# Kernel optimization log

Measured on AMD Instinct MI355X. Metric: run time of the kernel, lower is better.

The kernel has to match this reference:

```python
"""Hybrid Griffin-style decoder trunk: DEPTH layers, each = (adaLN-modulated pre-RMSNorm ->
parallel RG-LRU branch + stick-breaking attention branch, merged by per-channel sigmoid gates,
one output projection) followed by (adaLN-modulated pre-RMSNorm -> gated MLP with causal
depthwise conv between up-projection and activation).

Inputs:  x (BATCH, SEQ, D_MODEL) float32, c (BATCH, D_MODEL) float32, per-layer parameters
         stacked along a leading DEPTH axis.
Output:  (BATCH, SEQ, D_MODEL)
"""
import math
import jax, jax.numpy as jnp
from jax import lax
import numpy as np

D_MODEL = 1024
BATCH = 4
SEQ = 8192
DEPTH = 2

D_RNN = D_MODEL
RNN_HEADS = 8
RNN_BLOCK = D_RNN // RNN_HEADS
RNN_CONV = 4
RG_C = 8.0
ATT_HEADS = 8
HEAD_DIM = 128
ATT_WIDTH = ATT_HEADS * HEAD_DIM
Q_BLOCK = 128
D_FF = 3 * D_MODEL
FFN_CONV = 3
EPS = 1e-6
IN_SPLITS = (D_RNN, D_RNN, ATT_WIDTH, ATT_WIDTH, ATT_WIDTH, D_MODEL, D_MODEL)
D_IN = sum(IN_SPLITS)


def rmsnorm(x, g):
    x32 = x.astype(jnp.float32)
    y = x32 * lax.rsqrt(jnp.mean(x32 * x32, axis=-1, keepdims=True) + EPS)
    return (y * g.astype(jnp.float32)).astype(x.dtype)


def causal_dwconv(x, w, b):
    k_w = w.shape[0]
    s = x.shape[1]
    xp = jnp.pad(x, ((0, 0), (k_w - 1, 0), (0, 0)))
    out = b + w[0] * xp[:, 0:s]
    for k in range(1, k_w):
        out = out + w[k] * xp[:, k:k + s]
    return out


def rg_lru(x, wa, ba, wx, bx, lam):
    b_, s_, c_ = x.shape
    xh = x.reshape(b_, s_, RNN_HEADS, RNN_BLOCK)
    r = jax.nn.sigmoid(jnp.einsum('bshi,hij->bshj', xh, wa).reshape(b_, s_, c_) + ba)
    i = jax.nn.sigmoid(jnp.einsum('bshi,hij->bshj', xh, wx).reshape(b_, s_, c_) + bx)
    log_a = -RG_C * r.astype(jnp.float32) * jax.nn.softplus(-lam.astype(jnp.float32))
    a = jnp.exp(log_a)
    mult = jnp.sqrt(-jnp.expm1(2.0 * log_a))
    u = mult * (i * x).astype(jnp.float32)

    def step(h, inp):
        a_t, u_t = inp
        h = a_t * h + u_t
        return h, h

    h0 = jnp.zeros((b_, c_), jnp.float32)
    _, hs = lax.scan(step, h0, (jnp.swapaxes(a, 0, 1), jnp.swapaxes(u, 0, 1)))
    return jnp.swapaxes(hs, 0, 1).astype(x.dtype)


def head_rmsnorm(x, g):
    return rmsnorm(x, g)


def stick_breaking_attention(q, k, v):
    b_, s_, h_, d_ = q.shape
    nb = s_ // Q_BLOCK
    scale = 1.0 / math.sqrt(d_)
    kh = jnp.transpose(k, (0, 2, 1, 3))
    vh = jnp.transpose(v, (0, 2, 1, 3))
    qb = jnp.transpose(q.reshape(b_, nb, Q_BLOCK, h_, d_), (1, 0, 3, 2, 4))
    key_pos = jnp.arange(s_)

    def one_block(args):
        q_blk, blk = args
        q_pos = blk * Q_BLOCK + jnp.arange(Q_BLOCK)
        mask = key_pos[None, :] < q_pos[:, None]
        z = jnp.einsum('bhqd,bhkd->bhqk', q_blk, kh).astype(jnp.float32) * scale
        log_beta = jax.nn.log_sigmoid(z)
        log_1mb = jnp.where(mask, log_beta - z, 0.0)
        suffix = lax.cumsum(log_1mb, axis=3, reverse=True) - log_1mb
        attn = jnp.where(mask, jnp.exp(log_beta + suffix), 0.0)
        return jnp.einsum('bhqk,bhkd->bhqd', attn.astype(v.dtype), vh)

    out = lax.map(one_block, (qb, jnp.arange(nb)))
    return jnp.transpose(out, (1, 0, 3, 2, 4)).reshape(b_, s_, h_ * d_)


def setup_inputs(seed: int = 0) -> dict:
    key = jax.random.key(seed)
    ks = jax.random.split(key, 24)
    n = jax.random.normal
    L, D = DEPTH, D_MODEL
    u = jax.random.uniform(ks[10], (L, D_RNN), minval=0.9, maxval=0.999)
    a0 = u ** (1.0 / RG_C)
    lam = jnp.log(a0) - jnp.log1p(-a0)
    return {
        "x": n(ks[0], (BATCH, SEQ, D), jnp.float32),
        "c": n(ks[1], (BATCH, D), jnp.float32),
        "ada_w": n(ks[2], (L, D, 6 * D), jnp.float32) * (0.5 * D ** -0.5),
        "ada_b": n(ks[3], (L, 6 * D), jnp.float32) * 0.01,
        "norm1_g": 1.0 + 0.05 * n(ks[4], (L, D), jnp.float32),
        "w_in": n(ks[5], (L, D, D_IN), jnp.float32) * D ** -0.5,
        "conv_w": n(ks[6], (L, RNN_CONV, D_RNN), jnp.float32) * RNN_CONV ** -0.5,
        "conv_b": n(ks[7], (L, D_RNN), jnp.float32) * 0.01,
        "rg_wa": n(ks[8], (L, RNN_HEADS, RNN_BLOCK, RNN_BLOCK), jnp.float32) * RNN_BLOCK ** -0.5,
        "rg_ba": n(ks[9], (L, D_RNN), jnp.float32) * 0.01,
        "rg_wx": n(ks[11], (L, RNN_HEADS, RNN_BLOCK, RNN_BLOCK), jnp.float32) * RNN_BLOCK ** -0.5,
        "rg_bx": n(ks[12], (L, D_RNN), jnp.float32) * 0.01,
        "rg_lambda": lam.astype(jnp.float32),
        "q_norm_g": 1.0 + 0.05 * n(ks[13], (L, HEAD_DIM), jnp.float32),
        "k_norm_g": 1.0 + 0.05 * n(ks[14], (L, HEAD_DIM), jnp.float32),
        "w_out": n(ks[15], (L, D, D), jnp.float32) * D ** -0.5,
        "norm2_g": 1.0 + 0.05 * n(ks[16], (L, D), jnp.float32),
        "ffn_up": n(ks[17], (L, D, 2 * D_FF), jnp.float32) * D ** -0.5,
        "ffn_conv_w": n(ks[18], (L, FFN_CONV, 2 * D_FF), jnp.float32) * FFN_CONV ** -0.5,
        "ffn_conv_b": n(ks[19], (L, 2 * D_FF), jnp.float32) * 0.01,
        "ffn_down": n(ks[20], (L, D_FF, D), jnp.float32) * D_FF ** -0.5,
    }


def reference(x, c, ada_w, ada_b, norm1_g, w_in, conv_w, conv_b, rg_wa, rg_ba, rg_wx, rg_bx,
              rg_lambda, q_norm_g, k_norm_g, w_out, norm2_g, ffn_up, ffn_conv_w, ffn_conv_b,
              ffn_down):
    b_, s_, d_ = x.shape
    cuts = np.cumsum(IN_SPLITS)[:-1].tolist()
    for l in range(DEPTH):
        mod = c @ ada_w[l] + ada_b[l]
        sh1, sc1, gt1, sh2, sc2, gt2 = [m[:, None, :] for m in jnp.split(mod, 6, axis=-1)]

        h = rmsnorm(x, norm1_g[l]) * (1.0 + sc1) + sh1
        p = h @ w_in[l]
        xr, yr, q, k, v, ga, gb = jnp.split(p, cuts, axis=-1)

        xr = causal_dwconv(xr, conv_w[l], conv_b[l])
        y_a = rg_lru(xr, rg_wa[l], rg_ba[l], rg_wx[l], rg_bx[l], rg_lambda[l]) * jax.nn.gelu(yr)

        q = head_rmsnorm(q.reshape(b_, s_, ATT_HEADS, HEAD_DIM), q_norm_g[l])
        k = head_rmsnorm(k.reshape(b_, s_, ATT_HEADS, HEAD_DIM), k_norm_g[l])
        v = v.reshape(b_, s_, ATT_HEADS, HEAD_DIM)
        y_b = stick_breaking_attention(q, k, v)

        mix = jax.nn.sigmoid(ga) * y_a + jax.nn.sigmoid(gb) * y_b
        x = x + gt1 * (mix @ w_out[l])

        h2 = rmsnorm(x, norm2_g[l]) * (1.0 + sc2) + sh2
        up = causal_dwconv(h2 @ ffn_up[l], ffn_conv_w[l], ffn_conv_b[l])
        g_ff, v_ff = jnp.split(up, 2, axis=-1)
        x = x + gt2 * ((jax.nn.gelu(g_ff) * v_ff) @ ffn_down[l])
    return x
```

## Files before the change

kernel.hip:

```cpp
#include <hip/hip_runtime.h>
#include <hip/hip_cooperative_groups.h>
#include <cstdio>
#include <cstdint>
namespace cg = cooperative_groups;
__device__ __forceinline__ int opaque_tid(int wv) { int t; asm volatile("v_mbcnt_lo_u32_b32 %0, -1, 0\n\tv_mbcnt_hi_u32_b32 %0, -1, %0" : "=v"(t)); return t | (wv << 6); }
__device__ __forceinline__ int opaque_bid() { int t = blockIdx.x; asm volatile("" : "+s"(t)); return t; }
namespace pg8 {
#define PG8_LAS __attribute__((address_space(3)))
typedef unsigned short bf16_t;
typedef short bf16x8 __attribute__((ext_vector_type(8)));
typedef float f32x4 __attribute__((ext_vector_type(4)));
typedef unsigned u32x4 __attribute__((ext_vector_type(4)));
constexpr int BM = 256, BK = 64, HALF = 128, HTB = HALF * BK * 2  , STAGE_BYTES = 8 * HTB, NXCD = 8, WGM = 8;

__host__ __device__ __forceinline__ int lds_byte(int r, int c) { const int st = (r >> 4) * 2 + (c >> 5), rr = r & 15, cc = c & 31, ob = rr * 64 + cc * 2; return st * 1024 + (ob ^ (((ob >> 9) & 1) << 5)); }
__host__ __device__ __forceinline__ void stage_rc(int b, int& R, int& C) { const int st = b / 1024, sb = b % 1024, swz = sb ^ (((sb >> 9) & 1) << 5); R = (st >> 1) * 16 + swz / 64; C = (st & 1) * 32 + (swz % 64) / 2; }
__host__ __device__ __forceinline__ int perm32(int rho) { const int n = rho >> 4, i = rho & 15; return 8 * (i >> 2) + 4 * n + (i & 3); }

struct Unit { int pm, pn; };
struct Gemm { const bf16_t* A; const bf16_t* Bt; int M, N, K; };

struct StaticOrder {
    int nM, nN, nwg, G, c;
    __host__ __device__ void init(int M, int N, int G_, int c_) { nM = M / BM; nN = N / BM; nwg = nM * nN; G = G_; c = c_; }
// ... 125 lines not shown
#undef PG8_WAIT_L
#undef PG8_BAR
#undef PG8_SCHED
}
}
typedef pg8::bf16_t bf16_t;
typedef pg8::bf16x8 bf16x8;
typedef pg8::f32x4 f32x4;
typedef pg8::u32x4 u32x4;
typedef unsigned u32x2 __attribute__((ext_vector_type(2)));
#define LAS __attribute__((address_space(3)))

constexpr int DM = 1024, NB = 4, SEQ = 8192, MTOK = NB * SEQ, DIN = 7168, DFF = 3072, DFF2 = 6144, NL = 2;
constexpr int NTH = 512;
constexpr float EPS = 1e-6f;
constexpr int RT = 128, NT = SEQ / RT;
constexpr size_t WS_BAR = 0;
constexpr size_t WS_MOD = 16384;
constexpr size_t WS_GW = WS_MOD + (size_t)NL * NB * 6144 * 4;
constexpr size_t WS_SUM = WS_GW + (size_t)NL * 2 * 8 * 128 * 128 * 2;
constexpr size_t WS_HIN = WS_SUM + (size_t)NB * NT * 1024 * 2 * 4;
constexpr size_t WS_W = (WS_HIN + (size_t)NB * NT * 1024 * 4 + 4095) / 4096 * 4096;
constexpr size_t W_IN_E = (size_t)DIN * DM, W_OUT_E = (size_t)DM * DM, W_UP_E = (size_t)DFF2 * DM, W_DN_E = (size_t)DM * DFF, W_LAYER_E = W_IN_E + W_OUT_E + W_UP_E + W_DN_E;
constexpr size_t WS_XN = WS_W + NL * W_LAYER_E * 2;
constexpr size_t PBUF = (size_t)MTOK * DM * 2;
constexpr size_t WS_P = WS_XN + PBUF;
constexpr size_t WS_END = WS_P + 5 * PBUF;
constexpr size_t ACT_BYTES = (size_t)MTOK * DFF * 2;

__device__ __forceinline__ float bf2f(bf16_t b) { return __uint_as_float(((unsigned)b) << 16); }
__device__ __forceinline__ unsigned pk2(float lo, float hi) { unsigned r; asm volatile("v_cvt_pk_bf16_f32 %0, %1, %2" : "=v"(r) : "v"(lo), "v"(hi)); return r; }
__device__ __forceinline__ float bflo(unsigned w) { return __uint_as_float(w << 16); }
__device__ __forceinline__ float bfhi(unsigned w) { return __uint_as_float(w & 0xffff0000u); }
__device__ __forceinline__ float sigmoidf_(float x) { return __builtin_amdgcn_rcpf(1.0f + __expf(-x)); }
__device__ __forceinline__ float gelu_tanh(float x) { const float u = 1.5957691216057308f * (x + 0.044715f * x * x * x); return x * sigmoidf_(u); }

struct EpiSplit {
    static constexpr bool PERM = true, AFTER_DRAIN = false;
    bf16_t* base; size_t tstride; int modes; int skip3;
    __device__ __forceinline__ void operator()(const f32x4 (&acc)[2][2][4][2], const pg8::Unit& u, int wr, int wc, int fr, int fq) const {
        const int colt = u.pn * 256, t = colt >> 10; const int mode = (modes >> (4 * t)) & 15;
        bf16_t* o = base + (size_t)(t + ((skip3 && t == 3) ? 1 : 0)) * tstride; const int col0 = (colt & 1023) + wc * 32 + 8 * fq; const int row0 = u.pm * 256 + wr * 64 + fr;
#pragma unroll
        for (int ai = 0; ai < 2; ++ai)
#pragma unroll
            for (int m = 0; m < 4; ++m) { bf16_t* rowp = o + (size_t)(row0 + ai * 128 + m * 16) * DM + col0;
#pragma unroll
                for (int bj = 0; bj < 2; ++bj) { f32x4 v0 = acc[ai][bj][m][0], v1 = acc[ai][bj][m][1];
                    if (mode == 1) {
#pragma unroll
                        for (int j = 0; j < 4; ++j) { v0[j] = gelu_tanh(v0[j]); v1[j] = gelu_tanh(v1[j]); } }
                    else if (mode == 2) {
#pragma unroll
                        for (int j = 0; j < 4; ++j) { v0[j] = sigmoidf_(v0[j]); v1[j] = sigmoidf_(v1[j]); } }
                    u32x4 w; w.x = pk2(v0[0], v0[1]); w.y = pk2(v0[2], v0[3]); w.z = pk2(v1[0], v1[1]); w.w = pk2(v1[2], v1[3]);
                    *(u32x4*)(rowp + bj * 128) = w; } }
    }
};
struct EpiPlain {
    static constexpr bool PERM = true, AFTER_DRAIN = false;
    bf16_t* o; int ldc;
    __device__ __forceinline__ void operator()(const f32x4 (&acc)[2][2][4][2], const pg8::Unit& u, int wr, int wc, int fr, int fq) const {
        const int col0 = u.pn * 256 + wc * 32 + 8 * fq; const int row0 = u.pm * 256 + wr * 64 + fr;
#pragma unroll
        for (int ai = 0; ai < 2; ++ai)
#pragma unroll
// ... 169 lines not shown
    LAS float* t = (LAS float*)lds;
    const int tid = opaque_tid(wv); const int G = gridDim.x;
    int g = blockIdx.x; if (g >= NL * TILES_L) return;
    int mi, tile; tile_of(g, mi, tile); TMat m = tmat_of(a, mi);
    f32x4 v0, v1;
    { const int k0 = (tile / m.ntn) * 64, n0 = (tile % m.ntn) * 64; const float* p = m.W + (size_t)(k0 + (tid >> 4)) * m.N + n0 + (tid & 15) * 4; v0 = *(const f32x4*)p; v1 = *(const f32x4*)(p + (size_t)32 * m.N); }
    for (;;) {
        const int k0 = (tile / m.ntn) * 64, n0 = (tile % m.ntn) * 64; const TMat cm = m;
        { const int k = tid >> 4, n = (tid & 15) * 4;
          t[k * 65 + n] = v0[0]; t[k * 65 + n + 1] = v0[1]; t[k * 65 + n + 2] = v0[2]; t[k * 65 + n + 3] = v0[3];
          t[(k + 32) * 65 + n] = v1[0]; t[(k + 32) * 65 + n + 1] = v1[1]; t[(k + 32) * 65 + n + 2] = v1[2]; t[(k + 32) * 65 + n + 3] = v1[3]; }
        g += G; const bool more = g < NL * TILES_L;
        if (more) { tile_of(g, mi, tile); m = tmat_of(a, mi); const int k1 = (tile / m.ntn) * 64, n1 = (tile % m.ntn) * 64;
            const float* p = m.W + (size_t)(k1 + (tid >> 4)) * m.N + n1 + (tid & 15) * 4; v0 = *(const f32x4*)p; v1 = *(const f32x4*)(p + (size_t)32 * m.N); }
        __syncthreads();
        { const int n = tid >> 3, p = tid & 7; float v[8];
#pragma unroll
          for (int e = 0; e < 8; ++e) v[e] = t[(p * 8 + e) * 65 + n];
          u32x4 w; w.x = pk2(v[0], v[1]); w.y = pk2(v[2], v[3]); w.z = pk2(v[4], v[5]); w.w = pk2(v[6], v[7]);
          int nr = n0 + n; if (cm.rmode == 1) nr = nr < 2048 ? nr : (nr < 5120 ? nr + 2048 : nr - 3072);
          else if (cm.rmode == 2) nr = nr < DFF ? ((nr >> 7) * 256 + (nr & 127)) : (((nr - DFF) >> 7) * 256 + 128 + ((nr - DFF) & 127));
          *(u32x4*)(cm.Wt + (size_t)nr * cm.K + k0 + p * 8) = w; }
        __syncthreads();
        if (!more) break;
    }
}
__device__ void norm_phase(const float* __restrict__ x, const float* __restrict__ g, const float* __restrict__ modl  , int shk, int sck, bf16_t* __restrict__ xn, const int wv) {
    const int tid = opaque_tid(wv); const int w = tid >> 6, lane = tid & 63;
    for (int row = blockIdx.x * 8 + w; row < MTOK; row += gridDim.x * 8) {
        const int b = row / SEQ; const float* xr = x + (size_t)row * DM; f32x4 v[4]; float ss = 0.f;
#pragma unroll
        for (int i = 0; i < 4; ++i) { v[i] = *(const f32x4*)(xr + lane * 4 + 256 * i); ss += v[i][0] * v[i][0] + v[i][1] * v[i][1] + v[i][2] * v[i][2] + v[i][3] * v[i][3]; }
#pragma unroll
        for (int o = 32; o >= 1; o >>= 1) ss += __shfl_xor(ss, o);
        const float rstd = rsqrtf(ss * (1.0f / DM) + EPS);
        const float* sh = modl + (size_t)b * 6144 + shk * 1024; const float* sc = modl + (size_t)b * 6144 + sck * 1024;
#pragma unroll
        for (int i = 0; i < 4; ++i) { const int c = lane * 4 + 256 * i; const f32x4 gg = *(const f32x4*)(g + c), s1 = *(const f32x4*)(sc + c), s0 = *(const f32x4*)(sh + c);
            f32x4 y;
#pragma unroll
            for (int j = 0; j < 4; ++j) y[j] = v[i][j] * rstd * gg[j] * (1.0f + s1[j]) + s0[j];
            u32x2 o; o.x = pk2(y[0], y[1]); o.y = pk2(y[2], y[3]); *(u32x2*)(xn + (size_t)row * DM + c) = o; }
    }
}
constexpr int KP = 272, VP = 136;
constexpr float DEAD = 1e-30f;
__device__ void attn_phase(ArgsP a, int l, LAS unsigned char* lds, const int wv) {
    const int tid = opaque_tid(wv), w = __builtin_amdgcn_readfirstlane(tid >> 6), lane = tid & 63, fr = lane & 15, fq = lane >> 4;
    LAS unsigned char* Ks = lds; LAS unsigned char* Vt = lds + 64 * KP; LAS int* flags = (LAS int*)(lds + 64 * KP + 128 * VP);
    const bf16_t* Qb = (const bf16_t*)(a->ws + WS_P); bf16_t* Yb = (bf16_t*)(a->ws + WS_P + 3 * PBUF); const bf16_t* Kb = (const bf16_t*)(a->ws + WS_P + PBUF); const bf16_t* Vb = (const bf16_t*)(a->ws + WS_P + 2 * PBUF);
    const float* gq = a->in[13] + l * 128; const float* gk = a->in[14] + l * 128;
    const int sp = tid & 15, skp = tid >> 4;
    float gks[8];
#pragma unroll
    for (int e = 0; e < 8; ++e) gks[e] = gk[sp * 8 + e];
    const int nunits = NB * 8 * (SEQ / 256);
    for (int unit = blockIdx.x; unit < nunits; unit += gridDim.x) {
        const int qt = (SEQ / 256 - 1) - unit / (NB * 8), bh = unit % (NB * 8), b = bh >> 3, hh = bh & 7;
        const size_t rowbase = (size_t)b * SEQ; const int t0 = qt * 256, r0 = t0 + 32 * w;
        int kb = qt * 4 + 3;
        u32x4 kr[2], vr[2];
#pragma unroll
        for (int i = 0; i < 2; ++i) { const size_t grow = rowbase + kb * 64 + 2 * skp + i; kr[i] = *(const u32x4*)(Kb + grow * DM + hh * 128 + sp * 8); vr[i] = *(const u32x4*)(Vb + grow * DM + hh * 128 + sp * 8); }
        bf16x8 qf[2][4];
#pragma unroll
        for (int rb = 0; rb < 2; ++rb) {
            const bf16_t* qp = Qb + (rowbase + r0 + 16 * rb + fr) * DM + hh * 128 + 8 * fq; u32x4 raw[4]; float ss = 0.f;
#pragma unroll
            for (int ks = 0; ks < 4; ++ks) { raw[ks] = *(const u32x4*)(qp + 32 * ks);
#pragma unroll
                for (int j = 0; j < 4; ++j) { const float x0 = bflo(raw[ks][j]), x1 = bfhi(raw[ks][j]); ss += x0 * x0 + x1 * x1; } }
            ss += __shfl_xor(ss, 16); ss += __shfl_xor(ss, 32);
            const float rs = rsqrtf(ss * (1.0f / 128.0f) + EPS) * (0.08838834764831845f * 1.4426950408889634f);
#pragma unroll
            for (int ks = 0; ks < 4; ++ks) { u32x4 o;
#pragma unroll
                for (int j = 0; j < 4; ++j) { const int d = 32 * ks + 8 * fq + 2 * j; o[j] = pk2(bflo(raw[ks][j]) * rs * gq[d], bfhi(raw[ks][j]) * rs * gq[d + 1]); }
                qf[rb][ks] = __builtin_bit_cast(bf16x8, o); }
        }
        f32x4 O[2][8];
#pragma unroll
        for (int rb = 0; rb < 2; ++rb)
#pragma unroll
            for (int db = 0; db < 8; ++db) O[rb][db] = (f32x4){0.f, 0.f, 0.f, 0.f};
        float carry[2] = {1.f, 1.f};
        bool alive = true;
        for (;;) {
#pragma unroll
            for (int i = 0; i < 2; ++i) { float x[8]; float ss = 0.f;
#pragma unroll
                for (int j = 0; j < 4; ++j) { x[2 * j] = bflo(kr[i][j]); x[2 * j + 1] = bfhi(kr[i][j]); ss += x[2 * j] * x[2 * j] + x[2 * j + 1] * x[2 * j + 1]; }
                ss += __shfl_xor(ss, 1); ss += __shfl_xor(ss, 2); ss += __shfl_xor(ss, 4); ss += __shfl_xor(ss, 8);
                const float rs = rsqrtf(ss * (1.0f / 128.0f) + EPS);
                u32x4 o;
#pragma unroll
                for (int j = 0; j < 4; ++j) o[j] = pk2(x[2 * j] * rs * gks[2 * j], x[2 * j + 1] * rs * gks[2 * j + 1]);
                *(LAS u32x4*)(Ks + (2 * skp + i) * KP + sp * 16) = o; }
            { const int wsz = skp ^ (sp & 14);
#pragma unroll
              for (int j = 0; j < 4; ++j) { *(LAS unsigned*)(Vt + (sp * 8 + 2 * j) * VP + wsz * 4) = (vr[0][j] & 0xffffu) | (vr[1][j] << 16); *(LAS unsigned*)(Vt + (sp * 8 + 2 * j + 1) * VP + wsz * 4) = (vr[0][j] >> 16) | (vr[1][j] & 0xffff0000u); } }
            __syncthreads();
            if (kb > 0) {
#pragma unroll
                for (int i = 0; i < 2; ++i) { const size_t grow = rowbase + (kb - 1) * 64 + 2 * skp + i; kr[i] = *(const u32x4*)(Kb + grow * DM + hh * 128 + sp * 8); vr[i] = *(const u32x4*)(Vb + grow * DM + hh * 128 + sp * 8); } }
            const bool active = alive && (kb * 64 < r0 + 31);
            if (active) {
                f32x4 S[2][4];
#pragma unroll
                for (int nb = 0; nb < 4; ++nb) {
                    bf16x8 kf[4];
#pragma unroll
                    for (int ks = 0; ks < 4; ++ks) kf[ks] = *(const LAS bf16x8*)(Ks + (16 * nb + fr) * KP + (32 * ks + 8 * fq) * 2);
#pragma unroll
                    for (int rb = 0; rb < 2; ++rb) { f32x4 sacc = (f32x4){0.f, 0.f, 0.f, 0.f};
#pragma unroll
                        for (int ks = 0; ks < 4; ++ks) sacc = __builtin_amdgcn_mfma_f32_16x16x32_bf16(kf[ks], qf[rb][ks], sacc, 0, 0, 0);
                        S[rb][nb] = sacc; }
                }
                const bool diag = (kb * 64 + 63 >= r0);
                unsigned pw[2][4][2];
#pragma unroll
                for (int rb = 0; rb < 2; ++rb) {
                    const int q = r0 + 16 * rb + fr; float bt[4][4], suf[4][4], T[4], ab[4];
#pragma unroll
                    for (int nb = 0; nb < 4; ++nb) { float run = 1.f;
#pragma unroll
                        for (int e = 3; e >= 0; --e) { const float z2 = __builtin_amdgcn_fmed3f(S[rb][nb][e], -115.f, 115.f);
                            const float E = __builtin_amdgcn_exp2f(-z2); float be = __builtin_amdgcn_rcpf(1.0f + E); float om = E * be;
                            if (diag) { const bool mk = (kb * 64 + 16 * nb + 4 * fq + e) < q; be = mk ? be : 0.f; om = mk ? om : 1.f; }
                            bt[nb][e] = be; suf[nb][e] = run; run *= om; }
                        const float g1 = __shfl_xor(run, 16), g2 = __shfl_xor(run, 32), g3 = __shfl_xor(g1, 32);
                        T[nb] = (run * g1) * (g2 * g3); ab[nb] = fq == 0 ? (g1 * g2 * g3) : fq == 1 ? (g2 * g3) : fq == 2 ? g1 : 1.f; }
                    float hi = carry[rb];
#pragma unroll
                    for (int nb = 3; nb >= 0; --nb) { const float base = hi * ab[nb];
                        pw[rb][nb][0] = pk2(bt[nb][0] * base * suf[nb][0], bt[nb][1] * base * suf[nb][1]); pw[rb][nb][1] = pk2(bt[nb][2] * base * suf[nb][2], bt[nb][3] * base * suf[nb][3]); hi *= T[nb]; }
                    carry[rb] = hi;
                }
#pragma unroll
                for (int ks2 = 0; ks2 < 2; ++ks2) {
                    bf16x8 pf[2];
#pragma unroll
                    for (int rb = 0; rb < 2; ++rb) { u32x4 t; t.x = pw[rb][2 * ks2][0]; t.y = pw[rb][2 * ks2][1]; t.z = pw[rb][2 * ks2 + 1][0]; t.w = pw[rb][2 * ks2 + 1][1]; pf[rb] = __builtin_bit_cast(bf16x8, t); }
#pragma unroll
                    for (int db = 0; db < 8; ++db) { const LAS unsigned char* vrow = Vt + (16 * db + fr) * VP;
                        const u32x2 va = *(const LAS u32x2*)(vrow + 4 * ((16 * ks2 + 2 * fq) ^ (2 * db))), vb = *(const LAS u32x2*)(vrow + 4 * ((16 * ks2 + 8 + 2 * fq) ^ (2 * db)));
                        u32x4 t; t.x = va.x; t.y = va.y; t.z = vb.x; t.w = vb.y; const bf16x8 vf = __builtin_bit_cast(bf16x8, t);
#pragma unroll
                        for (int rb = 0; rb < 2; ++rb) O[rb][db] = __builtin_amdgcn_mfma_f32_16x16x32_bf16(vf, pf[rb], O[rb][db], 0, 0, 0); }
                }
                alive = !__all((carry[0] < DEAD) && (carry[1] < DEAD));
            }
            if (lane == 0) flags[w] = alive ? 1 : 0;
            __syncthreads();
            int any = 0;
#pragma unroll
            for (int ww = 0; ww < 8; ++ww) any |= flags[ww];
            --kb;
            if (!any || kb < 0) break;
        }
#pragma unroll
        for (int rb = 0; rb < 2; ++rb) { bf16_t* op = Yb + (rowbase + r0 + 16 * rb + fr) * DM + hh * 128 + 4 * fq;
#pragma unroll
            for (int db = 0; db < 8; ++db) { u32x2 o; o.x = pk2(O[rb][db][0], O[rb][db][1]); o.y = pk2(O[rb][db][2], O[rb][db][3]); *(u32x2*)(op + 16 * db) = o; } }
    }
}
constexpr int XP = 272;
__device__ void rnn_phase(ArgsP a, int l, LAS unsigned char* lds, const int wv) {
    const int tid = opaque_tid(wv), w = __builtin_amdgcn_readfirstlane(tid >> 6), lane = tid & 63, fr = lane & 15, fq = lane >> 4;
    LAS unsigned char* XC = lds; LAS unsigned char* HT = lds + RT * XP; LAS unsigned char* PT = lds + 2 * RT * XP;
    const bf16_t* XR = (const bf16_t*)(a->ws + WS_P); const bf16_t* GY = (const bf16_t*)(a->ws + WS_P + PBUF); bf16_t* SGA = (bf16_t*)(a->ws + WS_P + 2 * PBUF);
    bf16_t* SGB = (bf16_t*)(a->ws + WS_P + 4 * PBUF); const bf16_t* YB = (const bf16_t*)(a->ws + WS_P + 3 * PBUF);
    float* SUM = (float*)(a->ws + WS_SUM);
    const bf16_t* gw = (const bf16_t*)(a->ws + WS_GW) + (size_t)l * 2 * 8 * 16384;
    const float* cw = a->in[6] + (size_t)l * 4 * DM; const float* cb = a->in[7] + (size_t)l * DM;
    const float* ba = a->in[9] + (size_t)l * DM; const float* bx = a->in[11] + (size_t)l * DM; const float* lam = a->in[12] + (size_t)l * DM;
    const int sp = tid & 15, tg = tid >> 4;
    const int nunits = NB * 8 * NT;
    for (int unit = blockIdx.x; unit < nunits; unit += gridDim.x) {
        const int hh = unit & 7, b = (unit >> 3) & 3, j = unit >> 5; const int t0 = j * RT; const size_t rowbase = (size_t)b * SEQ;
        const int cbase = hh * 128;
        { u32x4 r[7];
#pragma unroll
          for (int i = 0; i < 7; ++i) { const int ts = t0 + 4 * tg - 3 + i; r[i] = (u32x4){0, 0, 0, 0}; if (ts >= 0) r[i] = *(const u32x4*)(XR + (rowbase + ts) * DM + cbase + sp * 8); }
          float wvv[4][8], bv[8];
#pragma unroll
          for (int e = 0; e < 8; ++e) { bv[e] = cb[cbase + sp * 8 + e];
#pragma unroll
              for (int k = 0; k < 4; ++k) wvv[k][e] = cw[k * DM + cbase + sp * 8 + e]; }
#pragma unroll
          for (int i = 0; i < 4; ++i) { float acc[8];
#pragma unroll
              for (int e = 0; e < 8; ++e) acc[e] = bv[e];
#pragma unroll
              for (int k = 0; k < 4; ++k) {
#pragma unroll
                  for (int jj = 0; jj < 4; ++jj) { acc[2 * jj] += wvv[k][2 * jj] * bflo(r[i + k][jj]); acc[2 * jj + 1] += wvv[k][2 * jj + 1] * bfhi(r[i + k][jj]); } }
              u32x4 o; o.x = pk2(acc[0], acc[1]); o.y = pk2(acc[2], acc[3]); o.z = pk2(acc[4], acc[5]); o.w = pk2(acc[6], acc[7]);
              *(LAS u32x4*)(XC + (4 * tg + i) * XP + sp * 16) = o; } }
        bf16x8 wa[4], wx[4];
        { const bf16_t* pa = gw + ((size_t)(0 * 8 + hh) * 128 + 16 * w + fr) * 128 + 8 * fq; const bf16_t* px = gw + ((size_t)(1 * 8 + hh) * 128 + 16 * w + fr) * 128 + 8 * fq;
#pragma unroll
          for (int ks = 0; ks < 4; ++ks) { wa[ks] = *(const bf16x8*)(pa + 32 * ks); wx[ks] = *(const bf16x8*)(px + 32 * ks); } }
        const int c = cbase + 16 * w + fr;
        const float bac = ba[c], bxc = bx[c]; const float lm = lam[c];
        const float sp8l = 8.0f * 1.4426950408889634f * (fmaxf(-lm, 0.f) + __logf(1.0f + __expf(-fabsf(lm))));
        __syncthreads();
        f32x4 A[8], U[8];
#pragma unroll
        for (int mb = 0; mb < 8; ++mb) { f32x4 ra = (f32x4){0.f, 0.f, 0.f, 0.f}, rx = ra;
#pragma unroll
            for (int ks = 0; ks < 4; ++ks) { const bf16x8 xf = *(const LAS bf16x8*)(XC + (16 * mb + fr) * XP + (32 * ks + 8 * fq) * 2);
                ra = __builtin_amdgcn_mfma_f32_16x16x32_bf16(xf, wa[ks], ra, 0, 0, 0); rx = __builtin_amdgcn_mfma_f32_16x16x32_bf16(xf, wx[ks], rx, 0, 0, 0); }
#pragma unroll
            for (int e = 0; e < 4; ++e) { const float r = __builtin_amdgcn_rcpf(1.0f + __builtin_amdgcn_exp2f(-1.4426950408889634f * (ra[e] + bac)));
                const float ig = __builtin_amdgcn_rcpf(1.0f + __builtin_amdgcn_exp2f(-1.4426950408889634f * (rx[e] + bxc)));
                const float la2 = -sp8l * r; const float av = __builtin_amdgcn_exp2f(la2);
                const float x2 = 1.3862943611198906f * la2;
                const float om = x2 > -0.02f ? -x2 * (1.0f + x2 * (0.5f + x2 * (1.0f / 6.0f))) : 1.0f - av * av;
                const float xc = bf2f(*(const LAS bf16_t*)(XC + (16 * mb + 4 * fq + e) * XP + (16 * w + fr) * 2));
                ra[e] = av; rx[e] = __builtin_amdgcn_sqrtf(om) * ig * xc; }
            A[mb] = ra; U[mb] = rx; }
        u32x4 mg[4], ms1[4], ms2[4], myb[4];
#pragma unroll
        for (int i = 0; i < 4; ++i) { const size_t go = (rowbase + t0 + 4 * tg + i) * DM + cbase + sp * 8; mg[i] = *(const u32x4*)(GY + go); ms1[i] = *(const u32x4*)(SGA + go); ms2[i] = *(const u32x4*)(SGB + go); myb[i] = *(const u32x4*)(YB + go); }
        float H = 0.f, Pp = 1.0f;
#pragma unroll
        for (int mb = 0; mb < 8; ++mb) {
            float Ag = A[mb][0] * A[mb][1] * A[mb][2] * A[mb][3];
            float Ug = ((U[mb][0] * A[mb][1] + U[mb][1]) * A[mb][2] + U[mb][2]) * A[mb][3] + U[mb][3];
            { const float a1 = __shfl_up(Ag, 16), u1 = __shfl_up(Ug, 16); if (fq >= 1) { Ug = Ag * u1 + Ug; Ag = Ag * a1; } }
            { const float a2 = __shfl_up(Ag, 32), u2 = __shfl_up(Ug, 32); if (fq >= 2) { Ug = Ag * u2 + Ug; Ag = Ag * a2; } }
            const float ap = __shfl_up(Ag, 16), up = __shfl_up(Ug, 16);
            float h = fq == 0 ? H : ap * H + up, p = fq == 0 ? Pp : ap * Pp;
#pragma unroll
            for (int e = 0; e < 4; ++e) { h = A[mb][e] * h + U[mb][e]; p *= A[mb][e]; const unsigned hp2 = pk2(h, p); const int off = (16 * mb + 4 * fq + e) * XP + (16 * w + fr) * 2;
                *(LAS bf16_t*)(HT + off) = (bf16_t)(hp2 & 0xffff); *(LAS bf16_t*)(PT + off) = (bf16_t)(hp2 >> 16); }
            const float Am = __shfl(Ag, 48 + fr), Um = __shfl(Ug, 48 + fr);
            H = Am * H + Um; Pp *= Am;
        }
        if (fq == 0) { float* sm = SUM + (((size_t)b * NT + j) * DM + c) * 2; sm[0] = Pp; sm[1] = H; }
        __syncthreads();
#pragma unroll
        for (int i = 0; i < 4; ++i) { const int tl = 4 * tg + i; const size_t go = (rowbase + t0 + tl) * DM + cbase + sp * 8;
            const u32x4 hv = *(const LAS u32x4*)(HT + tl * XP + sp * 16), pv = *(const LAS u32x4*)(PT + tl * XP + sp * 16);
            u32x4 o0, o1;
#pragma unroll
            for (int jj = 0; jj < 4; ++jj) { const float ga = bflo(ms1[i][jj]) * bflo(mg[i][jj]), gb = bfhi(ms1[i][jj]) * bfhi(mg[i][jj]);
                o0[jj] = pk2(ga * bflo(hv[jj]) + bflo(ms2[i][jj]) * bflo(myb[i][jj]), gb * bfhi(hv[jj]) + bfhi(ms2[i][jj]) * bfhi(myb[i][jj]));
                o1[jj] = pk2(ga * bflo(pv[jj]), gb * bfhi(pv[jj])); }
            *(u32x4*)(SGB + go) = o0; *(u32x4*)(SGA + go) = o1; }
    }
}
__device__ void carry_phase(ArgsP a, const int wv) {
    const float* SUM = (const float*)(a->ws + WS_SUM); float* HIN = (float*)(a->ws + WS_HIN);
    const int gt = blockIdx.x * NTH + opaque_tid(wv); if (gt >= NB * DM) return;
    const int b = gt / DM, c = gt % DM; float H = 0.f;
#pragma unroll 8
    for (int j = 0; j < NT; ++j) { const size_t o = ((size_t)b * NT + j) * DM + c; HIN[o] = H; const float p = SUM[o * 2], h = SUM[o * 2 + 1]; H = p * H + h; }
}
__device__ void mix_phase(ArgsP a, const int wv) {
    const bf16_t* M0 = (const bf16_t*)(a->ws + WS_P + 4 * PBUF); const bf16_t* M1 = (const bf16_t*)(a->ws + WS_P + 2 * PBUF); bf16_t* MIX = (bf16_t*)(a->ws + WS_XN); const float* HIN = (const float*)(a->ws + WS_HIN);
    for (int it = blockIdx.x * NTH + opaque_tid(wv); it < (MTOK / 32) * (DM / 8); it += gridDim.x * NTH) {
        const int pc = it & 127, rg = it >> 7; const int row0 = rg * 32, b = row0 / SEQ, j = (row0 % SEQ) / RT;
        const float* hp = HIN + ((size_t)b * NT + j) * DM + pc * 8; const f32x4 h0 = *(const f32x4*)hp, h1 = *(const f32x4*)(hp + 4);
#pragma unroll 8
        for (int r = 0; r < 32; ++r) { const size_t go = (size_t)(row0 + r) * DM + pc * 8; const u32x4 m0 = *(const u32x4*)(M0 + go), m1 = *(const u32x4*)(M1 + go); u32x4 o;
            o.x = pk2(bflo(m0.x) + bflo(m1.x) * h0[0], bfhi(m0.x) + bfhi(m1.x) * h0[1]); o.y = pk2(bflo(m0.y) + bflo(m1.y) * h0[2], bfhi(m0.y) + bfhi(m1.y) * h0[3]);
            o.z = pk2(bflo(m0.z) + bflo(m1.z) * h1[0], bfhi(m0.z) + bfhi(m1.z) * h1[1]); o.w = pk2(bflo(m0.w) + bflo(m1.w) * h1[2], bfhi(m0.w) + bfhi(m1.w) * h1[3]);
            *(u32x4*)(MIX + go) = o; }
    }
}
__device__ void ffn_fixup(ArgsP a, int l, const int wv) {
    bf16_t* ACT = (bf16_t*)(a->ws + WS_P); const bf16_t* HALO = (const bf16_t*)(a->ws + WS_P + ACT_BYTES);
    const float* cw = a->in[18] + (size_t)l * 3 * DFF2; const float* cb = a->in[19] + (size_t)l * DFF2;
    const int nitems = (MTOK / 128) * (DFF / 8);
    for (int it = blockIdx.x * NTH + opaque_tid(wv); it < nitems; it += gridDim.x * NTH) {
        const int cgp = it % (DFF / 8), wb = it / (DFF / 8); const int c0 = cgp * 8, t0 = wb * 128; const bool first = (t0 & (SEQ - 1)) == 0;
        const bf16_t* hc = HALO + (size_t)wb * 4 * DFF2; const bf16_t* hpv = hc - 4 * DFF2;
        u32x4 z = (u32x4){0, 0, 0, 0}; u32x4 gm2 = z, gm1 = z, vm2 = z, vm1 = z;
        if (!first) { gm2 = *(const u32x4*)(hpv + 2 * DFF2 + c0); gm1 = *(const u32x4*)(hpv + 3 * DFF2 + c0); vm2 = *(const u32x4*)(hpv + 2 * DFF2 + DFF + c0); vm1 = *(const u32x4*)(hpv + 3 * DFF2 + DFF + c0); }
        const u32x4 g0 = *(const u32x4*)(hc + c0), g1 = *(const u32x4*)(hc + DFF2 + c0), v0 = *(const u32x4*)(hc + DFF + c0), v1 = *(const u32x4*)(hc + DFF2 + DFF + c0);
        u32x4 o0, o1;
#pragma unroll
        for (int jj = 0; jj < 4; ++jj) {
            float r0[2], r1[2];
#pragma unroll
            for (int hl = 0; hl < 2; ++hl) { const int c = c0 + 2 * jj + hl;
                const float wg0 = cw[c], wg1 = cw[DFF2 + c], wg2 = cw[2 * DFF2 + c], wv0 = cw[DFF + c], wv1 = cw[DFF2 + DFF + c], wv2 = cw[2 * DFF2 + DFF + c], bg = cb[c], bv = cb[DFF + c];
                const float G2 = hl ? bfhi(gm2[jj]) : bflo(gm2[jj]), G1 = hl ? bfhi(gm1[jj]) : bflo(gm1[jj]), Ga = hl ? bfhi(g0[jj]) : bflo(g0[jj]), Gb = hl ? bfhi(g1[jj]) : bflo(g1[jj]);
                const float V2 = hl ? bfhi(vm2[jj]) : bflo(vm2[jj]), V1 = hl ? bfhi(vm1[jj]) : bflo(vm1[jj]), Va = hl ? bfhi(v0[jj]) : bflo(v0[jj]), Vb = hl ? bfhi(v1[jj]) : bflo(v1[jj]);
                r0[hl] = gelu_tanh(bg + wg0 * G2 + wg1 * G1 + wg2 * Ga) * (bv + wv0 * V2 + wv1 * V1 + wv2 * Va);
                r1[hl] = gelu_tanh(bg + wg0 * G1 + wg1 * Ga + wg2 * Gb) * (bv + wv0 * V1 + wv1 * Va + wv2 * Vb); }
            o0[jj] = pk2(r0[0], r0[1]); o1[jj] = pk2(r1[0], r1[1]); }
        *(u32x4*)(ACT + (size_t)t0 * DFF + c0) = o0; *(u32x4*)(ACT + (size_t)(t0 + 1) * DFF + c0) = o1;
    }
}
constexpr int LDS_BYTES = 136 * 1024;
__global__ void __launch_bounds__(NTH, 2) mk_fwd(Args a_unused) {
    ArgsP a = (ArgsP)__builtin_amdgcn_kernarg_segment_ptr(); asm volatile("" : "+s"(a));
    const int wv = __builtin_amdgcn_readfirstlane(threadIdx.x >> 6);
    extern __shared__ __attribute__((aligned(16))) unsigned char lds_raw[];
    LAS unsigned char* lds = (LAS unsigned char*)lds_raw;
    cg::grid_group grid = cg::this_grid();
    volatile LAS unsigned* xbst = (volatile LAS unsigned*)(lds + LDS_BYTES - 16);
    if (threadIdx.x < 4) xbst[threadIdx.x] = 0u;
    __syncthreads();
    const XcdBarrier xbar = xcd_barrier_post((unsigned*)(a->ws + WS_BAR), xbst);
    const int G = gridDim.x, bid = blockIdx.x;
    float* mod = (float*)(a->ws + WS_MOD);
    bf16_t* XN = (bf16_t*)(a->ws + WS_XN); bf16_t* P = (bf16_t*)(a->ws + WS_P);
#ifndef REPMASK
#define REPMASK 0
#endif
#ifndef XSYNC
#define XSYNC 0
#endif
#define RUN(k, ...) for (int _r = 0; _r < (((REPMASK >> (k)) & 1) ? 2 : 1); ++_r) { __VA_ARGS__ xcd_barrier(xbar, wv); }
    for (int _r = 0; _r < ((REPMASK & 1) ? 2 : 1); ++_r) { p0_mod(a, lds, wv); p0_weights(a, lds, wv); grid.sync(); }
    for (int _x = 0; _x < XSYNC; ++_x) xcd_barrier(xbar, wv);
    for (int l = 0; l < NL; ++l) {
        const float* modl = mod + (size_t)l * NB * 6144;
        const bf16_t* wl = (const bf16_t*)(a->ws + WS_W) + (size_t)l * W_LAYER_E;
        const float* xin = l == 0 ? a->in[0] : a->out;
        RUN(1, norm_phase(xin, a->in[4] + l * DM, modl, 0, 1, XN, wv);)
        RUN(2, { pg8::Gemm g{XN, wl + (size_t)4096 * DM, MTOK, 3072, DM}; pg8::StaticOrder S; S.init(MTOK, 3072, G, bid);
          EpiSplit E{P, (size_t)MTOK * DM, 0x0000, 0}; pg8::gemm_phase<EpiSplit, pg8::StaticOrder, true, true>(lds, g, S, E, wv); })
        RUN(3, attn_phase(a, l, lds, wv);)
        RUN(4, { pg8::Gemm g{XN, wl, MTOK, 4096, DM}; pg8::StaticOrder S; S.init(MTOK, 4096, G, bid);
          EpiSplit E{P, (size_t)MTOK * DM, 0x2210, 1}; pg8::gemm_phase<EpiSplit, pg8::StaticOrder, true, true>(lds, g, S, E, wv); })
        RUN(5, rnn_phase(a, l, lds, wv);)
// ... 36 lines not shown
```

Before: 3.361 ms.

## Restructure stick-breaking attention with 4-slot K/V ring and per-wave diagonal start

Attention now stages the four diagonal key blocks into a 4-slot LDS ring up front. Each wave starts at its own diagonal key block, so only its first step applies the causal mask, and later blocks are prefetched into the ring while computing. The q-norm gain is folded into the k-norm gain, and the sigmoid/cumulative-product math is factored into a templated helper that uses packed float2 operations. Shuffles are replaced with direct ds_bpermute calls. LDS use grows slightly and an extra barrier is added per unit, which could affect occupancy.

```diff
diff --git a/kernel.hip b/kernel.hip
--- a/kernel.hip
+++ b/kernel.hip
@@ -181,6 +181,7 @@
 __device__ __forceinline__ unsigned pk2(float lo, float hi) { unsigned r; asm volatile("v_cvt_pk_bf16_f32 %0, %1, %2" : "=v"(r) : "v"(lo), "v"(hi)); return r; }
 __device__ __forceinline__ float bflo(unsigned w) { return __uint_as_float(w << 16); }
 __device__ __forceinline__ float bfhi(unsigned w) { return __uint_as_float(w & 0xffff0000u); }
+__device__ __forceinline__ float lane_get(float x, int srclane) { return __builtin_bit_cast(float, __builtin_amdgcn_ds_bpermute(srclane << 2, __builtin_bit_cast(int, x))); }
 __device__ __forceinline__ float sigmoidf_(float x) { return __builtin_amdgcn_rcpf(1.0f + __expf(-x)); }
 __device__ __forceinline__ float gelu_tanh(float x) { const float u = 1.5957691216057308f * (x + 0.044715f * x * x * x); return x * sigmoidf_(u); }
 
@@ -416,7 +417,7 @@
 #pragma unroll
         for (int i = 0; i < 4; ++i) { v[i] = *(const f32x4*)(xr + lane * 4 + 256 * i); ss += v[i][0] * v[i][0] + v[i][1] * v[i][1] + v[i][2] * v[i][2] + v[i][3] * v[i][3]; }
 #pragma unroll
-        for (int o = 32; o >= 1; o >>= 1) ss += __shfl_xor(ss, o);
+        for (int o = 32; o >= 1; o >>= 1) ss += lane_get(ss, lane ^ o);
         const float rstd = rsqrtf(ss * (1.0f / DM) + EPS);
         const float* sh = modl + (size_t)b * 6144 + shk * 1024; const float* sc = modl + (size_t)b * 6144 + sck * 1024;
 #pragma unroll
@@ -428,24 +429,75 @@
     }
 }
 constexpr int KP = 272, VP = 136;
+constexpr int ASLOT = 64 * KP + 128 * VP;
 constexpr float DEAD = 1e-30f;
+typedef float f32x2 __attribute__((ext_vector_type(2)));
+template <bool DIAG>
+__device__ __forceinline__ void sb_weights(const f32x4 (&S)[4], float& carry, unsigned (&pw)[4][2], int q, int key0, int fq, int lane) {
+    {
+        f32x2 w01[4], w23[4]; float T[4], ab[4];
+#pragma unroll
+        for (int nb = 0; nb < 4; ++nb) {
+            float E[4], be[4];
+#pragma unroll
+            for (int e = 0; e < 4; ++e) E[e] = __builtin_amdgcn_exp2f(-__builtin_amdgcn_fmed3f(S[nb][e], -115.f, 115.f));
+            const f32x2 d01 = (f32x2){E[0], E[1]} + 1.0f, d23 = (f32x2){E[2], E[3]} + 1.0f;
+            be[0] = __builtin_amdgcn_rcpf(d01.x); be[1] = __builtin_amdgcn_rcpf(d01.y); be[2] = __builtin_amdgcn_rcpf(d23.x); be[3] = __builtin_amdgcn_rcpf(d23.y);
+            f32x2 b01 = (f32x2){be[0], be[1]}, b23 = (f32x2){be[2], be[3]};
+            f32x2 o01 = (f32x2){E[0], E[1]} * b01, o23 = (f32x2){E[2], E[3]} * b23;
+            if (DIAG) { const int k = key0 + 16 * nb;
+                const bool m0 = k + 0 < q, m1 = k + 1 < q, m2 = k + 2 < q, m3 = k + 3 < q;
+                b01.x = m0 ? b01.x : 0.f; o01.x = m0 ? o01.x : 1.f; b01.y = m1 ? b01.y : 0.f; o01.y = m1 ? o01.y : 1.f; b23.x = m2 ? b23.x : 0.f; o23.x = m2 ? o23.x : 1.f; b23.y = m3 ? b23.y : 0.f; o23.y = m3 ? o23.y : 1.f; }
+            const float s1 = o23.y * o23.x, s0 = s1 * o01.y, run = s0 * o01.x;
+            w01[nb] = b01 * (f32x2){s0, s1}; w23[nb] = b23 * (f32x2){o23.y, 1.0f};
+            const float g1 = lane_get(run, lane ^ 16), g2 = lane_get(run, lane ^ 32), g3 = lane_get(g1, lane ^ 32);
+            const float g23 = g2 * g3; T[nb] = (run * g1) * g23; ab[nb] = fq == 0 ? (g1 * g23) : fq == 1 ? g23 : fq == 2 ? g1 : 1.f; }
+        float hi = carry;
+#pragma unroll
+        for (int nb = 3; nb >= 0; --nb) { const float base = hi * ab[nb]; const f32x2 p01 = w01[nb] * base, p23 = w23[nb] * base;
+            pw[nb][0] = pk2(p01.x, p01.y); pw[nb][1] = pk2(p23.x, p23.y); hi *= T[nb]; }
+        carry = hi;
+    }
+}
+__device__ __forceinline__ void attn_stage(LAS unsigned char* Ks, LAS unsigned char* Vt, const u32x4 (&kr)[2], const u32x4 (&vr)[2], const float (&gks)[8], int sp, int skp, int lane) {
+#pragma unroll
+    for (int i = 0; i < 2; ++i) { float x[8]; float ss = 0.f;
+#pragma unroll
+        for (int j = 0; j < 4; ++j) { x[2 * j] = bflo(kr[i][j]); x[2 * j + 1] = bfhi(kr[i][j]); ss += x[2 * j] * x[2 * j] + x[2 * j + 1] * x[2 * j + 1]; }
+        ss += lane_get(ss, lane ^ 1); ss += lane_get(ss, lane ^ 2); ss += lane_get(ss, lane ^ 4); ss += lane_get(ss, lane ^ 8);
+        const float rs = rsqrtf(ss * (1.0f / 128.0f) + EPS);
+        u32x4 o;
+#pragma unroll
+        for (int j = 0; j < 4; ++j) o[j] = pk2(x[2 * j] * rs * gks[2 * j], x[2 * j + 1] * rs * gks[2 * j + 1]);
+        *(LAS u32x4*)(Ks + (2 * skp + i) * KP + sp * 16) = o; }
+    const int wsz = skp ^ (sp & 14);
+#pragma unroll
+    for (int j = 0; j < 4; ++j) { *(LAS unsigned*)(Vt + (sp * 8 + 2 * j) * VP + wsz * 4) = (vr[0][j] & 0xffffu) | (vr[1][j] << 16); *(LAS unsigned*)(Vt + (sp * 8 + 2 * j + 1) * VP + wsz * 4) = (vr[0][j] >> 16) | (vr[1][j] & 0xffff0000u); }
+}
 __device__ void attn_phase(ArgsP a, int l, LAS unsigned char* lds, const int wv) {
     const int tid = opaque_tid(wv), w = __builtin_amdgcn_readfirstlane(tid >> 6), lane = tid & 63, fr = lane & 15, fq = lane >> 4;
-    LAS unsigned char* Ks = lds; LAS unsigned char* Vt = lds + 64 * KP; LAS int* flags = (LAS int*)(lds + 64 * KP + 128 * VP);
+    LAS int* flags = (LAS int*)(lds + 4 * ASLOT);
     const bf16_t* Qb = (const bf16_t*)(a->ws + WS_P); bf16_t* Yb = (bf16_t*)(a->ws + WS_P + 3 * PBUF); const bf16_t* Kb = (const bf16_t*)(a->ws + WS_P + PBUF); const bf16_t* Vb = (const bf16_t*)(a->ws + WS_P + 2 * PBUF);
     const float* gq = a->in[13] + l * 128; const float* gk = a->in[14] + l * 128;
     const int sp = tid & 15, skp = tid >> 4;
     float gks[8];
 #pragma unroll
-    for (int e = 0; e < 8; ++e) gks[e] = gk[sp * 8 + e];
+    for (int e = 0; e < 8; ++e) gks[e] = gk[sp * 8 + e] * gq[sp * 8 + e];
     const int nunits = NB * 8 * (SEQ / 256);
     for (int unit = blockIdx.x; unit < nunits; unit += gridDim.x) {
         const int qt = (SEQ / 256 - 1) - unit / (NB * 8), bh = unit % (NB * 8), b = bh >> 3, hh = bh & 7;
         const size_t rowbase = (size_t)b * SEQ; const int t0 = qt * 256, r0 = t0 + 32 * w;
-        int kb = qt * 4 + 3;
+        const int kbw = qt * 4 + (w >> 1);
+        const bf16_t* kbase = Kb + rowbase * DM + hh * 128 + sp * 8; const bf16_t* vbase = Vb + rowbase * DM + hh * 128 + sp * 8;
         u32x4 kr[2], vr[2];
 #pragma unroll
-        for (int i = 0; i < 2; ++i) { const size_t grow = rowbase + kb * 64 + 2 * skp + i; kr[i] = *(const u32x4*)(Kb + grow * DM + hh * 128 + sp * 8); vr[i] = *(const u32x4*)(Vb + grow * DM + hh * 128 + sp * 8); }
+        for (int h2 = 0; h2 < 2; ++h2) { u32x4 k4[2][2], v4[2][2];
+#pragma unroll
+          for (int i4 = 0; i4 < 2; ++i4)
+#pragma unroll
+              for (int i = 0; i < 2; ++i) { const size_t ro = (size_t)((qt * 4 + 2 * h2 + i4) * 64 + 2 * skp + i) * DM; k4[i4][i] = *(const u32x4*)(kbase + ro); v4[i4][i] = *(const u32x4*)(vbase + ro); }
+#pragma unroll
+          for (int i4 = 0; i4 < 2; ++i4) attn_stage(lds + (2 * h2 + i4) * ASLOT, lds + (2 * h2 + i4) * ASLOT + 64 * KP, k4[i4], v4[i4], gks, sp, skp, lane); }
         bf16x8 qf[2][4];
 #pragma unroll
         for (int rb = 0; rb < 2; ++rb) {
@@ -454,12 +506,12 @@
             for (int ks = 0; ks < 4; ++ks) { raw[ks] = *(const u32x4*)(qp + 32 * ks);
 #pragma unroll
                 for (int j = 0; j < 4; ++j) { const float x0 = bflo(raw[ks][j]), x1 = bfhi(raw[ks][j]); ss += x0 * x0 + x1 * x1; } }
-            ss += __shfl_xor(ss, 16); ss += __shfl_xor(ss, 32);
+            ss += lane_get(ss, lane ^ 16); ss += lane_get(ss, lane ^ 32);
             const float rs = rsqrtf(ss * (1.0f / 128.0f) + EPS) * (0.08838834764831845f * 1.4426950408889634f);
 #pragma unroll
             for (int ks = 0; ks < 4; ++ks) { u32x4 o;
 #pragma unroll
-                for (int j = 0; j < 4; ++j) { const int d = 32 * ks + 8 * fq + 2 * j; o[j] = pk2(bflo(raw[ks][j]) * rs * gq[d], bfhi(raw[ks][j]) * rs * gq[d + 1]); }
+                for (int j = 0; j < 4; ++j) o[j] = pk2(bflo(raw[ks][j]) * rs, bfhi(raw[ks][j]) * rs);
                 qf[rb][ks] = __builtin_bit_cast(bf16x8, o); }
         }
         f32x4 O[2][8];
@@ -469,57 +521,25 @@
             for (int db = 0; db < 8; ++db) O[rb][db] = (f32x4){0.f, 0.f, 0.f, 0.f};
         float carry[2] = {1.f, 1.f};
         bool alive = true;
-        for (;;) {
-#pragma unroll
-            for (int i = 0; i < 2; ++i) { float x[8]; float ss = 0.f;
-#pragma unroll
-                for (int j = 0; j < 4; ++j) { x[2 * j] = bflo(kr[i][j]); x[2 * j + 1] = bfhi(kr[i][j]); ss += x[2 * j] * x[2 * j] + x[2 * j + 1] * x[2 * j + 1]; }
-                ss += __shfl_xor(ss, 1); ss += __shfl_xor(ss, 2); ss += __shfl_xor(ss, 4); ss += __shfl_xor(ss, 8);
-                const float rs = rsqrtf(ss * (1.0f / 128.0f) + EPS);
-                u32x4 o;
-#pragma unroll
-                for (int j = 0; j < 4; ++j) o[j] = pk2(x[2 * j] * rs * gks[2 * j], x[2 * j + 1] * rs * gks[2 * j + 1]);
-                *(LAS u32x4*)(Ks + (2 * skp + i) * KP + sp * 16) = o; }
-            { const int wsz = skp ^ (sp & 14);
-#pragma unroll
-              for (int j = 0; j < 4; ++j) { *(LAS unsigned*)(Vt + (sp * 8 + 2 * j) * VP + wsz * 4) = (vr[0][j] & 0xffffu) | (vr[1][j] << 16); *(LAS unsigned*)(Vt + (sp * 8 + 2 * j + 1) * VP + wsz * 4) = (vr[0][j] >> 16) | (vr[1][j] & 0xffff0000u); } }
-            __syncthreads();
-            if (kb > 0) {
-#pragma unroll
-                for (int i = 0; i < 2; ++i) { const size_t grow = rowbase + (kb - 1) * 64 + 2 * skp + i; kr[i] = *(const u32x4*)(Kb + grow * DM + hh * 128 + sp * 8); vr[i] = *(const u32x4*)(Vb + grow * DM + hh * 128 + sp * 8); } }
-            const bool active = alive && (kb * 64 < r0 + 31);
-            if (active) {
-                f32x4 S[2][4];
-#pragma unroll
-                for (int nb = 0; nb < 4; ++nb) {
-                    bf16x8 kf[4];
-#pragma unroll
-                    for (int ks = 0; ks < 4; ++ks) kf[ks] = *(const LAS bf16x8*)(Ks + (16 * nb + fr) * KP + (32 * ks + 8 * fq) * 2);
-#pragma unroll
-                    for (int rb = 0; rb < 2; ++rb) { f32x4 sacc = (f32x4){0.f, 0.f, 0.f, 0.f};
-#pragma unroll
-                        for (int ks = 0; ks < 4; ++ks) sacc = __builtin_amdgcn_mfma_f32_16x16x32_bf16(kf[ks], qf[rb][ks], sacc, 0, 0, 0);
-                        S[rb][nb] = sacc; }
-                }
-                const bool diag = (kb * 64 + 63 >= r0);
+        __syncthreads();
+        for (int s_ = 0;; ++s_) {
+            const int kb = kbw - s_, nbn = qt * 4 - s_ - 1;
+            if (nbn >= 0) {
+#pragma unroll
+                for (int i = 0; i < 2; ++i) { const size_t ro = (size_t)(nbn * 64 + 2 * skp + i) * DM; kr[i] = *(const u32x4*)(kbase + ro); vr[i] = *(const u32x4*)(vbase + ro); } }
+            if (alive && kb >= 0) {
+                const LAS unsigned char* Ks = lds + (kb & 3) * ASLOT; const LAS unsigned char* Vt = Ks + 64 * KP;
                 unsigned pw[2][4][2];
 #pragma unroll
                 for (int rb = 0; rb < 2; ++rb) {
-                    const int q = r0 + 16 * rb + fr; float bt[4][4], suf[4][4], T[4], ab[4];
-#pragma unroll
-                    for (int nb = 0; nb < 4; ++nb) { float run = 1.f;
-#pragma unroll
-                        for (int e = 3; e >= 0; --e) { const float z2 = __builtin_amdgcn_fmed3f(S[rb][nb][e], -115.f, 115.f);
-                            const float E = __builtin_amdgcn_exp2f(-z2); float be = __builtin_amdgcn_rcpf(1.0f + E); float om = E * be;
-                            if (diag) { const bool mk = (kb * 64 + 16 * nb + 4 * fq + e) < q; be = mk ? be : 0.f; om = mk ? om : 1.f; }
-                            bt[nb][e] = be; suf[nb][e] = run; run *= om; }
-                        const float g1 = __shfl_xor(run, 16), g2 = __shfl_xor(run, 32), g3 = __shfl_xor(g1, 32);
-                        T[nb] = (run * g1) * (g2 * g3); ab[nb] = fq == 0 ? (g1 * g2 * g3) : fq == 1 ? (g2 * g3) : fq == 2 ? g1 : 1.f; }
-                    float hi = carry[rb];
-#pragma unroll
-                    for (int nb = 3; nb >= 0; --nb) { const float base = hi * ab[nb];
-                        pw[rb][nb][0] = pk2(bt[nb][0] * base * suf[nb][0], bt[nb][1] * base * suf[nb][1]); pw[rb][nb][1] = pk2(bt[nb][2] * base * suf[nb][2], bt[nb][3] * base * suf[nb][3]); hi *= T[nb]; }
-                    carry[rb] = hi;
+                    f32x4 S[4];
+#pragma unroll
+                    for (int nb = 0; nb < 4; ++nb) { f32x4 sacc = (f32x4){0.f, 0.f, 0.f, 0.f};
+#pragma unroll
+                        for (int ks = 0; ks < 4; ++ks) { const bf16x8 kf = *(const LAS bf16x8*)(Ks + (16 * nb + fr) * KP + (32 * ks + 8 * fq) * 2); sacc = __builtin_amdgcn_mfma_f32_16x16x32_bf16(kf, qf[rb][ks], sacc, 0, 0, 0); }
+                        S[nb] = sacc; }
+                    if (s_ == 0) sb_weights<true>(S, carry[rb], pw[rb], r0 + 16 * rb + fr, kb * 64 + 4 * fq, fq, lane);
+                    else sb_weights<false>(S, carry[rb], pw[rb], r0 + 16 * rb + fr, kb * 64 + 4 * fq, fq, lane);
                 }
 #pragma unroll
                 for (int ks2 = 0; ks2 < 2; ++ks2) {
@@ -535,18 +555,20 @@
                 }
                 alive = !__all((carry[0] < DEAD) && (carry[1] < DEAD));
             }
-            if (lane == 0) flags[w] = alive ? 1 : 0;
+            if (lane == 0) flags[w] = (alive && kb >= 1) ? 1 : 0;
             __syncthreads();
             int any = 0;
 #pragma unroll
             for (int ww = 0; ww < 8; ++ww) any |= flags[ww];
-            --kb;
-            if (!any || kb < 0) break;
+            if (!any) break;
+            if (nbn >= 0) attn_stage(lds + (nbn & 3) * ASLOT, lds + (nbn & 3) * ASLOT + 64 * KP, kr, vr, gks, sp, skp, lane);
+            __syncthreads();
         }
 #pragma unroll
         for (int rb = 0; rb < 2; ++rb) { bf16_t* op = Yb + (rowbase + r0 + 16 * rb + fr) * DM + hh * 128 + 4 * fq;
 #pragma unroll
             for (int db = 0; db < 8; ++db) { u32x2 o; o.x = pk2(O[rb][db][0], O[rb][db][1]); o.y = pk2(O[rb][db][2], O[rb][db][3]); *(u32x2*)(op + 16 * db) = o; } }
+        __syncthreads();
     }
 }
 constexpr int XP = 272;
@@ -613,14 +635,14 @@
         for (int mb = 0; mb < 8; ++mb) {
             float Ag = A[mb][0] * A[mb][1] * A[mb][2] * A[mb][3];
             float Ug = ((U[mb][0] * A[mb][1] + U[mb][1]) * A[mb][2] + U[mb][2]) * A[mb][3] + U[mb][3];
-            { const float a1 = __shfl_up(Ag, 16), u1 = __shfl_up(Ug, 16); if (fq >= 1) { Ug = Ag * u1 + Ug; Ag = Ag * a1; } }
-            { const float a2 = __shfl_up(Ag, 32), u2 = __shfl_up(Ug, 32); if (fq >= 2) { Ug = Ag * u2 + Ug; Ag = Ag * a2; } }
-            const float ap = __shfl_up(Ag, 16), up = __shfl_up(Ug, 16);
+            { const float a1 = lane_get(Ag, lane - 16), u1 = lane_get(Ug, lane - 16); if (fq >= 1) { Ug = Ag * u1 + Ug; Ag = Ag * a1; } }
+            { const float a2 = lane_get(Ag, lane - 32), u2 = lane_get(Ug, lane - 32); if (fq >= 2) { Ug = Ag * u2 + Ug; Ag = Ag * a2; } }
+            const float ap = lane_get(Ag, lane - 16), up = lane_get(Ug, lane - 16);
             float h = fq == 0 ? H : ap * H + up, p = fq == 0 ? Pp : ap * Pp;
 #pragma unroll
             for (int e = 0; e < 4; ++e) { h = A[mb][e] * h + U[mb][e]; p *= A[mb][e]; const unsigned hp2 = pk2(h, p); const int off = (16 * mb + 4 * fq + e) * XP + (16 * w + fr) * 2;
                 *(LAS bf16_t*)(HT + off) = (bf16_t)(hp2 & 0xffff); *(LAS bf16_t*)(PT + off) = (bf16_t)(hp2 >> 16); }
-            const float Am = __shfl(Ag, 48 + fr), Um = __shfl(Ug, 48 + fr);
+            const float Am = lane_get(Ag, 48 + fr), Um = lane_get(Ug, 48 + fr);
             H = Am * H + Um; Pp *= Am;
         }
         if (fq == 0) { float* sm = SUM + (((size_t)b * NT + j) * DM + c) * 2; sm[0] = Pp; sm[1] = H; }
@@ -680,7 +702,7 @@
         *(u32x4*)(ACT + (size_t)t0 * DFF + c0) = o0; *(u32x4*)(ACT + (size_t)(t0 + 1) * DFF + c0) = o1;
     }
 }
-constexpr int LDS_BYTES = 136 * 1024;
+constexpr int LDS_BYTES = 137 * 1024;
 __global__ void __launch_bounds__(NTH, 2) mk_fwd(Args a_unused) {
     ArgsP a = (ArgsP)__builtin_amdgcn_kernarg_segment_ptr(); asm volatile("" : "+s"(a));
     const int wv = __builtin_amdgcn_readfirstlane(threadIdx.x >> 6);
```

After: 3.324 ms. About the same (-1.1%).
